# Performance work log

Hardware: AMD Instinct MI355X
Metric: run time of the kernel (lower is better)

Reference implementation:

```python
import math
import jax, jax.numpy as jnp
from jax import lax

D_MODEL = 2048
BATCH = 4
SEQ = 8192
DEPTH = 4
DEC_BATCH = 8
DEC_SEQ = 64
PAST_LEN = 4096

CHUNK = 64
N_MIXERS = 2
N_MLA = (DEPTH + 1) // 2
N_SSM = DEPTH // 2
N_HEADS = 16
QK_NOPE = 128
QK_ROPE = 64
QK_HEAD = QK_NOPE + QK_ROPE
V_HEAD = 128
Q_LORA = 512
KV_LORA = 256
ROPE_THETA = 10000.0
Q_BLOCK = 128
SSM_GROUP = 16
N_GROUPS = D_MODEL // SSM_GROUP
SSM_STATE = 64
SSM_BLOCK = CHUNK
DT_MIN = 0.001
DT_MAX = 0.1
D_FF = 5632
CONV_W = 3
EPS = 1e-6


def rms_norm(x, g):
    xf = x.astype(jnp.float32)
    y = xf * lax.rsqrt(jnp.mean(xf * xf, axis=-1, keepdims=True) + EPS)
    return (y * g.astype(jnp.float32)).astype(x.dtype)


def modulate(x, shift, scale):
    return x * (1 + scale[:, None, :]) + shift[:, None, :]


def rope(x, pos):
    half = QK_ROPE // 2
    inv = ROPE_THETA ** (-jnp.arange(half, dtype=jnp.float32) / half)
    ang = pos.astype(jnp.float32)[:, None] * inv[None, :]
    cos = jnp.cos(ang)[None, :, None, :]
    sin = jnp.sin(ang)[None, :, None, :]
    xf = x.astype(jnp.float32)
    x1, x2 = xf[..., :half], xf[..., half:]
    return jnp.concatenate([x1 * cos - x2 * sin, x1 * sin + x2 * cos], axis=-1).astype(x.dtype)


def chunk_causal_attention(q, k, v, q_pos, k_pos):
    scale = QK_HEAD ** -0.5
    k_chunk = k_pos // CHUNK

    def block(args):
        qb, pb = args
        s = jnp.einsum('bqhe,bkhe->bhqk', qb, k, preferred_element_type=jnp.float32) * scale
        allowed = k_chunk[None, :] <= (pb // CHUNK)[:, None]
        s = jnp.where(allowed[None, None], s, -jnp.inf)
        p = jax.nn.softmax(s, axis=-1).astype(v.dtype)
        return jnp.einsum('bhqk,bkhd->bqhd', p, v)

    B, Lq = q.shape[:2]
    if Lq <= Q_BLOCK:
        return block((q, q_pos))
    nb = Lq // Q_BLOCK
    qb = q.reshape(B, nb, Q_BLOCK, N_HEADS, QK_HEAD).transpose(1, 0, 2, 3, 4)
    pb = q_pos.reshape(nb, Q_BLOCK)
    o = lax.map(block, (qb, pb))
    return o.transpose(1, 0, 2, 3, 4).reshape(B, Lq, N_HEADS, V_HEAD)


def mla_keys_values(ckv, krope, w_ukv, g_kn, pos):
    B, L, _ = ckv.shape
    kv = (ckv @ w_ukv).reshape(B, L, N_HEADS, QK_NOPE + V_HEAD)
    k_nope, v = kv[..., :QK_NOPE], kv[..., QK_NOPE:]
    k_rope = jnp.broadcast_to(krope[:, :, None, :], (B, L, N_HEADS, QK_ROPE)).astype(k_nope.dtype)
    k = rms_norm(jnp.concatenate([k_nope, k_rope], axis=-1), g_kn)
    k = jnp.concatenate([k[..., :QK_NOPE], rope(k[..., QK_NOPE:], pos)], axis=-1)
    return k, v


def mla_mixer(h, past, i, prm):
    B, L, _ = h.shape
    P = 0 if past is None else past[0].shape[1]
    q_pos = P + jnp.arange(L, dtype=jnp.int32)
    q = rms_norm(h @ prm['mla_w_dq'][i], prm['mla_g_qa'][i]) @ prm['mla_w_uq'][i]
    q = rms_norm(q.reshape(B, L, N_HEADS, QK_HEAD), prm['mla_g_qn'][i])
    q = jnp.concatenate([q[..., :QK_NOPE], rope(q[..., QK_NOPE:], q_pos)], axis=-1)
    kv_a = h @ prm['mla_w_dkv'][i]
    ckv = rms_norm(kv_a[..., :KV_LORA], prm['mla_g_kva'][i])
    krope = kv_a[..., KV_LORA:]
    if past is None:
        ckv_all, krope_all = ckv, krope
    else:
        ckv_all = jnp.concatenate([past[0].astype(ckv.dtype), ckv], axis=1)
        krope_all = jnp.concatenate([past[1].astype(krope.dtype), krope], axis=1)
    k_pos = jnp.arange(P + L, dtype=jnp.int32)
    k, v = mla_keys_values(ckv_all, krope_all, prm['mla_w_ukv'][i], prm['mla_g_kn'][i], k_pos)
    o = chunk_causal_attention(q, k, v, q_pos, k_pos)
    out = o.reshape(B, L, N_HEADS * V_HEAD) @ prm['mla_w_o'][i]
    return out, ckv, krope


def linear_combine(left, right):
    a1, b1 = left
    a2, b2 = right
    return a1 * a2, a2 * b1 + b2


def s5_scan(u, h0, A_bar, B_bar, C):
    Bsz, L = u.shape[:2]
    blk = math.gcd(L, SSM_BLOCK)
    nb = L // blk
    ub = u.reshape(Bsz, nb, blk, N_GROUPS, SSM_GROUP).transpose(1, 0, 2, 3, 4)
    a = jnp.broadcast_to(A_bar[None, None], (1, blk, N_GROUPS, SSM_STATE))

    def step(h, u_blk):
        bu = jnp.einsum('blgp,gnp->blgn', u_blk.astype(jnp.complex64), B_bar)
        a_cum, x = lax.associative_scan(linear_combine, (a, bu), axis=1)
        x = x + a_cum * h[:, None]
        y = jnp.einsum('blgn,gpn->blgp', x, C).real
        return x[:, -1], y

    h_last, y = lax.scan(step, h0, ub)
    y = y.transpose(1, 0, 2, 3, 4).reshape(Bsz, L, N_GROUPS * SSM_GROUP)
    return y, h_last


def s5_mixer(h, past, i, prm):
    B, L, _ = h.shape
    A = lax.complex(prm['s5_a_re'][i].astype(jnp.float32), prm['s5_a_im'][i].astype(jnp.float32))
    dt = jnp.exp(prm['s5_log_dt'][i].astype(jnp.float32))[:, None]
    A_bar = jnp.exp(A * dt)
    Bc = lax.complex(prm['s5_b_re'][i].astype(jnp.float32), prm['s5_b_im'][i].astype(jnp.float32))
    B_bar = ((A_bar - 1) / A)[..., None] * Bc
    C = lax.complex(prm['s5_c_re'][i].astype(jnp.float32), prm['s5_c_im'][i].astype(jnp.float32))
    if past is None:
        h0 = jnp.zeros((B, N_GROUPS, SSM_STATE), jnp.complex64)
    else:
        h0 = lax.complex(past[0].astype(jnp.float32), past[1].astype(jnp.float32))
    u = h.astype(jnp.float32)
    y, h_last = s5_scan(u.reshape(B, L, N_GROUPS, SSM_GROUP), h0, A_bar, B_bar, C)
    y = y + prm['s5_d'][i].astype(jnp.float32) * u
    z = jax.nn.gelu(y).astype(h.dtype)
    out = (z @ prm['s5_w_glu'][i]) * jax.nn.sigmoid(z @ prm['s5_w_gate'][i])
    return out, h_last.real.astype(h.dtype), h_last.imag.astype(h.dtype)


def conv_ffn(h, past, l, prm):
    B, L, _ = h.shape
    g = h @ prm['ffn_w_gate'][l]
    if past is None:
        past = jnp.zeros((B, CONV_W - 1, D_FF), g.dtype)
    gp = jnp.concatenate([past.astype(g.dtype), g], axis=1)
    w = prm['ffn_conv_w'][l]
    gc = prm['ffn_conv_b'][l] + w[0] * gp[:, 0:L]
    for k in range(1, CONV_W):
        gc = gc + w[k] * gp[:, k:k + L]
    out = (jax.nn.silu(gc) * (h @ prm['ffn_w_up'][l])) @ prm['ffn_w_down'][l]
    return out, gp[:, L:]


def run_layer(l, x, c, mix_past, conv_past, prm):
    mod = jax.nn.silu(c) @ prm['w_mod'][l] + prm['b_mod'][l]
    sh_m, sc_m, gt_m, sh_f, sc_f, gt_f = jnp.split(mod, 6, axis=-1)
    h = modulate(rms_norm(x, prm['g_norm_mix'][l]), sh_m, sc_m)
    i = l // N_MIXERS
    if l % N_MIXERS == 0:
        out, s1, s2 = mla_mixer(h, mix_past, i, prm)
    else:
        out, s1, s2 = s5_mixer(h, mix_past, i, prm)
    x = x + gt_m[:, None, :] * out
    h = modulate(rms_norm(x, prm['g_norm_ffn'][l]), sh_f, sc_f)
    out, conv_new = conv_ffn(h, conv_past, l, prm)
    x = x + gt_f[:, None, :] * out
    return x, s1, s2, conv_new


def setup_inputs(seed: int = 0) -> dict:
    key = jax.random.key(seed)
    ks = iter(jax.random.split(key, 48))

    def nrm(shape, scale):
        return jax.random.normal(next(ks), shape, jnp.float32) * scale

    def gain(shape):
        return 1.0 + nrm(shape, 0.02)

    n_idx = jnp.arange(SSM_STATE, dtype=jnp.float32)
    inp = {}
    inp['x_prompt'] = nrm((BATCH, SEQ, D_MODEL), 1.0)
    inp['x_sample'] = nrm((DEC_BATCH, DEC_SEQ, D_MODEL), 1.0)
    inp['cache_mla_ckv'] = nrm((N_MLA, DEC_BATCH, PAST_LEN, KV_LORA), 1.0)
    inp['cache_mla_krope'] = nrm((N_MLA, DEC_BATCH, PAST_LEN, QK_ROPE), 1.0)
    inp['state_s5_re'] = nrm((N_SSM, DEC_BATCH, N_GROUPS, SSM_STATE), 0.1)
    inp['state_s5_im'] = nrm((N_SSM, DEC_BATCH, N_GROUPS, SSM_STATE), 0.1)
    inp['cache_ffn_conv'] = nrm((DEPTH, DEC_BATCH, CONV_W - 1, D_FF), 1.0)
    inp['c_prompt'] = nrm((BATCH, D_MODEL), 1.0)
    inp['c_sample'] = nrm((DEC_BATCH, D_MODEL), 1.0)
    inp['w_mod'] = nrm((DEPTH, D_MODEL, 6 * D_MODEL), 0.5 * D_MODEL ** -0.5)
    inp['b_mod'] = nrm((DEPTH, 6 * D_MODEL), 0.01)
    inp['g_norm_mix'] = gain((DEPTH, D_MODEL))
    inp['g_norm_ffn'] = gain((DEPTH, D_MODEL))
    inp['mla_w_dq'] = nrm((N_MLA, D_MODEL, Q_LORA), D_MODEL ** -0.5)
    inp['mla_g_qa'] = gain((N_MLA, Q_LORA))
    inp['mla_w_uq'] = nrm((N_MLA, Q_LORA, N_HEADS * QK_HEAD), Q_LORA ** -0.5)
    inp['mla_g_qn'] = gain((N_MLA, QK_HEAD))
    inp['mla_w_dkv'] = nrm((N_MLA, D_MODEL, KV_LORA + QK_ROPE), D_MODEL ** -0.5)
    inp['mla_g_kva'] = gain((N_MLA, KV_LORA))
    inp['mla_w_ukv'] = nrm((N_MLA, KV_LORA, N_HEADS * (QK_NOPE + V_HEAD)), KV_LORA ** -0.5)
    inp['mla_g_kn'] = gain((N_MLA, QK_HEAD))
    inp['mla_w_o'] = nrm((N_MLA, N_HEADS * V_HEAD, D_MODEL), (N_HEADS * V_HEAD) ** -0.5)
    inp['s5_a_re'] = -0.5 - jnp.abs(nrm((N_SSM, N_GROUPS, SSM_STATE), 0.01))
    inp['s5_a_im'] = math.pi * n_idx + nrm((N_SSM, N_GROUPS, SSM_STATE), 0.01)
    inp['s5_log_dt'] = jax.random.uniform(next(ks), (N_SSM, N_GROUPS), jnp.float32, math.log(DT_MIN), math.log(DT_MAX))
    inp['s5_b_re'] = nrm((N_SSM, N_GROUPS, SSM_STATE, SSM_GROUP), (2 * SSM_GROUP) ** -0.5)
    inp['s5_b_im'] = nrm((N_SSM, N_GROUPS, SSM_STATE, SSM_GROUP), (2 * SSM_GROUP) ** -0.5)
    inp['s5_c_re'] = nrm((N_SSM, N_GROUPS, SSM_GROUP, SSM_STATE), (2 * SSM_STATE) ** -0.5)
    inp['s5_c_im'] = nrm((N_SSM, N_GROUPS, SSM_GROUP, SSM_STATE), (2 * SSM_STATE) ** -0.5)
    inp['s5_d'] = nrm((N_SSM, D_MODEL), 1.0)
    inp['s5_w_glu'] = nrm((N_SSM, D_MODEL, D_MODEL), D_MODEL ** -0.5)
    inp['s5_w_gate'] = nrm((N_SSM, D_MODEL, D_MODEL), D_MODEL ** -0.5)
    inp['ffn_w_gate'] = nrm((DEPTH, D_MODEL, D_FF), D_MODEL ** -0.5)
    inp['ffn_w_up'] = nrm((DEPTH, D_MODEL, D_FF), D_MODEL ** -0.5)
    inp['ffn_conv_w'] = nrm((DEPTH, CONV_W, D_FF), CONV_W ** -0.5)
    inp['ffn_conv_b'] = nrm((DEPTH, D_FF), 0.01)
    inp['ffn_w_down'] = nrm((DEPTH, D_FF, D_MODEL), D_FF ** -0.5)
    return inp


# ... rest of the reference not shown
```

## Files before the change

kernel.hip:

```cpp
#include <hip/hip_runtime.h>
#include <cstdio>
#include <cstdint>

#ifndef MK_PER_PHASE
#define MK_PER_PHASE 0
#endif

#define LAS __attribute__((address_space(3)))
#define GAS __attribute__((address_space(1)))
typedef unsigned short bf16_t;
typedef short bf16x8 __attribute__((ext_vector_type(8)));
typedef short s16x4 __attribute__((ext_vector_type(4)));
typedef float f32x4 __attribute__((ext_vector_type(4)));
typedef float f32x2 __attribute__((ext_vector_type(2)));
typedef float f32x16 __attribute__((ext_vector_type(16)));
typedef unsigned u32x4 __attribute__((ext_vector_type(4)));
typedef unsigned u32x2 __attribute__((ext_vector_type(2)));

constexpr int DM = 2048, NPROMPT = 32768, NTOK = 33280, SEQ = 8192, DSEQ = 64, PAST = 4096, SKV = 4160, NKV = 66048, DFF = 5632;
constexpr int NH = 16, DQK = 192, QLORA = 512, KVLORA = 256;
constexpr int NSLOT = 12;
constexpr int NWAVES = 8;
constexpr float EPS = 1e-6f;
constexpr int NGRP = 128, NSUB = 2304;

constexpr size_t O_Y = 0, O_CKVP = 68157440, O_KRP = 84934656, O_CKVS = 89128960, O_KRS = 89391104, O_REP = 89456640, O_IMP = 89522176,
                 O_RES = 89587712, O_IMS = 89718784, O_CONVP = 89849856, O_CONVS = 90030080, O_END = 90390528;

constexpr size_t MiB = 1u << 20;
constexpr size_t WS_CTL = 0, CTL_ZERO_BYTES = 1 * MiB, WS_ZGATE = 128 * 1024;
constexpr size_t WS_MOD = 1 * MiB;
constexpr size_t WS_A16 = 4 * MiB;
constexpr size_t WS_KRSS = 5 * MiB;
constexpr size_t WS_ROPE = 6 * MiB;
constexpr size_t WS_W = 8 * MiB;
constexpr size_t WSZ_DQKV = 4 * MiB, WSZ_UQ = 3 * MiB, WSZ_UKV = 2 * MiB, WSZ_WO = 8 * MiB, WSZ_MLA = 17 * MiB;
constexpr size_t WS_MLA = WS_W;
constexpr size_t WSZ_GG = 16 * MiB, WSZ_BTY = 24 * MiB, WSZ_BTX = 16 * MiB, WSZ_S5 = 56 * MiB;
constexpr size_t WS_S5 = WS_MLA + 2 * WSZ_MLA;
constexpr size_t WSZ_FF1 = 22 * MiB, WSZ_FFN = 66 * MiB;
constexpr size_t WS_FFN = WS_S5 + 2 * WSZ_S5;
constexpr size_t WS_H = WS_FFN + 4 * WSZ_FFN;
constexpr size_t WS_XB = WS_H + 130 * MiB;
constexpr size_t WS_BIG = WS_XB + 130 * MiB;
constexpr size_t OY_QA = 0;
constexpr size_t OY_CKV = 33 * MiB;
constexpr size_t OY_STATQ = 100 * MiB;
constexpr size_t OY_RSTDQ = 102 * MiB;
constexpr size_t OY_R = 66 * MiB;
constexpr size_t WS_Q = WS_BIG;
constexpr size_t WS_KB = WS_Q + 195 * MiB;
constexpr size_t WS_QKVA = WS_KB;
constexpr size_t WS_G = WS_BIG;
constexpr size_t WS_HID = WS_BIG + 358 * MiB;
constexpr size_t WS_PART = WS_BIG + 716 * MiB;
constexpr size_t WS_PGU = WS_BIG + 764 * MiB;
constexpr size_t WS_UP = WS_BIG;
constexpr size_t WS_XLOC = WS_BIG + 216 * MiB;
constexpr size_t WS_END = WS_KB + 645 * MiB;
static_assert(WS_END <= 1536 * MiB, "workspace map");
static_assert(WS_HID + 358 * MiB <= WS_PART && WS_PART + 48 * MiB <= WS_PGU && WS_PGU + 48 * MiB <= WS_END && WS_XLOC + 144 * MiB <= WS_PART, "aliases");

constexpr int RING_BYTES = 131072;
constexpr int MISC_OFF = RING_BYTES;
constexpr int PAR_OFF = RING_BYTES + 1024 + 4096;
constexpr int LDS_BYTES = RING_BYTES + 1024 + 4096 + 2048;

#define RLX_AGENT __ATOMIC_RELAXED, __HIP_MEMORY_SCOPE_AGENT
#define LDS_WAIT() asm volatile("s_waitcnt lgkmcnt(0)" ::: "memory")
#define VM_WAIT() asm volatile("s_waitcnt vmcnt(0)" ::: "memory")

__device__ __forceinline__ unsigned cvt_pk_bf16(float lo, float hi) { unsigned r; asm volatile("v_cvt_pk_bf16_f32 %0, %1, %2" : "=v"(r) : "v"(lo), "v"(hi)); return r; }
__device__ __forceinline__ float bf_lo(unsigned w) { return __uint_as_float(w << 16); }
__device__ __forceinline__ float bf_hi(unsigned w) { return __uint_as_float(w & 0xffff0000u); }
__device__ __forceinline__ float bf1(bf16_t b) { return __uint_as_float(((unsigned)b) << 16); }
__device__ __forceinline__ float shx(float v, int m, int lane) { return __int_as_float(__builtin_amdgcn_ds_bpermute((lane ^ m) << 2, __float_as_int(v))); }
__device__ __forceinline__ float wave_sum(float v, int lane) {
#pragma unroll
    for (int o = 1; o < 64; o <<= 1) v += shx(v, o, lane);
    return v;
}
__device__ __forceinline__ float sum16(float v, int lane) {
#pragma unroll
    for (int o = 1; o < 16; o <<= 1) v += shx(v, o, lane);
    return v;
}
__device__ __forceinline__ int slot_of_row(int r) { return r < NPROMPT ? (r >> 13) : 4 + ((r - NPROMPT) >> 6); }
__device__ __forceinline__ float fast_sigmoid(float x) { return __builtin_amdgcn_rcpf(1.0f + __builtin_amdgcn_exp2f(-1.4426950408889634f * x)); }

#ifndef GEMM_SP2
#define GEMM_SP2 true
#endif
namespace pg8 {
constexpr int BM = 256, BK = 64, HALF = 128, HTB = HALF * BK * 2, STAGE_BYTES = 8 * HTB, NXCD = 8, WGM = 8;
__host__ __device__ __forceinline__ int lds_byte(int r, int c) { const int st = (r >> 4) * 2 + (c >> 5), rr = r & 15, cc = c & 31, ob = rr * 64 + cc * 2; return st * 1024 + (ob ^ (((ob >> 9) & 1) << 5)); }
__host__ __device__ __forceinline__ void stage_rc(int b, int& R, int& C) { const int st = b / 1024, sb = b % 1024, swz = sb ^ (((sb >> 9) & 1) << 5); R = (st >> 1) * 16 + swz / 64; C = (st & 1) * 32 + (swz % 64) / 2; }
__host__ __device__ __forceinline__ int perm32(int rho) { const int n = rho >> 4, i = rho & 15; return 8 * (i >> 2) + 4 * n + (i & 3); }

struct Unit { int pm, pn, ks; size_t koff; };
struct Gemm { const bf16_t* A; const bf16_t* Bt; int lda, ldb, K; size_t ksA, ksB, tsA, tsB; };
__device__ __forceinline__ Gemm gemm_rm(const bf16_t* A, const bf16_t* Bt, int lda, int ldb, int K) { return Gemm{A, Bt, lda, ldb, K, 128, 128, (size_t)512 * lda, (size_t)512 * ldb}; }
__device__ __forceinline__ size_t tiled_off(int row, int col, int nkt) { return (((size_t)(row >> 8) * nkt + (col >> 6)) * 256 + (row & 255)) * 64 + (col & 63); }

struct StaticOrder {
    int nM, nN, nwg, G, c, pnskip = 1 << 30, pnoff = 0;
    __device__ void init(int nM_, int nN_, int G_, int c_) { nM = nM_; nN = nN_; nwg = nM * nN; G = G_; c = c_; }
    __device__ bool next(int i, Unit& u) const {
        const long L = (long)i * G + c; if (L >= nwg) return false;
        int wgid = (int)L; { const int q = nwg / NXCD, r = nwg % NXCD, xcd = wgid % NXCD, off = wgid / NXCD; wgid = (xcd < r ? xcd * (q + 1) : r * (q + 1) + (xcd - r) * q) + off; }
        const int nig = WGM * nN, gid = wgid / nig, fm = gid * WGM, gsz = (nM - fm) < WGM ? (nM - fm) : WGM;
        u.pm = fm + ((wgid % nig) % gsz); { const int p_ = (wgid % nig) / gsz; u.pn = p_ + pnoff + (p_ >= pnskip ? 1 : 0); } u.ks = 0; u.koff = 0; return true;
    }
};
struct SplitOrder {
    int c, nN, nsplit; size_t kbytes;
    __device__ bool next(int i, Unit& u) const { if (i > 0 || c >= 2 * nN * nsplit) return false; const int ks = c % nsplit, t = c / nsplit; u.pm = 128 + t / nN; u.pn = t % nN; u.ks = ks; u.koff = ks * kbytes; return true; }
};
struct GroupOrder {
    int G, c;
    __device__ bool next(int i, Unit& u) const { const int L = i * G + c; if (L >= NGRP * 9) return false; const int g = L < NGRP * 8 ? L >> 3 : L - NGRP * 8, p = L < NGRP * 8 ? (L & 7) : 8;
        u.pm = 9 * g + p; u.pn = g; u.ks = 0; u.koff = 0; return true; }
};

template <class Epi, class Sched, bool ALIGN_EPI, bool SP2 = GEMM_SP2>
__device__ __forceinline__ void gemm_phase(LAS unsigned char* lds, const Gemm g, const Sched& S, const Epi& E, const int tid) {
    const int wid = __builtin_amdgcn_readfirstlane(tid >> 6), lane = tid & 63, wr = wid >> 2, wc = wid & 3, fr = lane & 15, fq = lane >> 4;
    const int K = g.K, nt = K / BK;
    unsigned voffA[2], voffB[2];
#pragma unroll
    for (int i = 0; i < 2; ++i) { int R, C; stage_rc(tid * 16 + i * 8192, R, C); const int Rb = Epi::PERM ? ((R & ~31) + perm32(R & 31)) : R;
        const int Ra = Epi::PERMA ? ((R & ~63) + ((R & 15) << 2) + ((R >> 4) & 3)) : R;
        voffA[i] = (unsigned)(Ra * g.lda + C) * 2u; voffB[i] = (unsigned)(Rb * g.ldb + C) * 2u; }
    const size_t kstepA = g.ksA, kstepB = g.ksB;
    const size_t hstepA = (size_t)HALF * g.lda * 2, hstepB = (size_t)HALF * g.ldb * 2;
    const size_t tstepA = g.tsA, tstepB = g.tsB;
    const unsigned ldsw = (unsigned)wid * 1024u;
    const int aoff = lds_byte(wr * 64 + fr, fq * 8), boff = lds_byte(wc * 32 + fr, fq * 8);
#define PG8_SA(b, h) (((b) * 2 + (h)) * HTB)
#define PG8_SB(b, h) ((4 + (b) * 2 + (h)) * HTB)
#define PG8_STAGE(bufoff, gbase, voff) do { _Pragma("unroll") for (int _i = 0; _i < 2; ++_i) \
        __builtin_amdgcn_global_load_lds((const unsigned*)((const char*)(gbase) + (voff)[_i]), (LAS unsigned*)(lds + (bufoff) + ldsw + _i * 8192), 16, 0, 0); } while (0)
#define PG8_LDA(dst, b, h) do { _Pragma("unroll") for (int m = 0; m < 4; ++m) _Pragma("unroll") for (int k = 0; k < 2; ++k) dst[m][k] = *(const LAS bf16x8*)(lds + PG8_SA(b, h) + aoff + m * 2048 + k * 1024); } while (0)
#define PG8_LDB(dst, b, h) do { _Pragma("unroll") for (int n = 0; n < 2; ++n) _Pragma("unroll") for (int k = 0; k < 2; ++k) dst[n][k] = *(const LAS bf16x8*)(lds + PG8_SB(b, h) + boff + n * 2048 + k * 1024); } while (0)
#define PG8_MMA(ai, bj, At, Bt) do { __builtin_amdgcn_s_setprio(1); _Pragma("unroll") for (int m = 0; m < 4; ++m) _Pragma("unroll") for (int n = 0; n < 2; ++n) _Pragma("unroll") for (int k = 0; k < 2; ++k) \
        acc[ai][bj][m][n] = __builtin_amdgcn_mfma_f32_16x16x32_bf16(Bt[n][k], At[m][k], acc[ai][bj][m][n], 0, 0, 0); __builtin_amdgcn_s_setprio(0); } while (0)
#define PG8_WAIT_V(n) asm volatile("s_waitcnt vmcnt(" #n ")" ::: "memory")
#define PG8_WAIT_L(n) asm volatile("s_waitcnt lgkmcnt(" #n ")" ::: "memory")
#define PG8_WAIT_VP(n) do { if constexpr (Epi::NPRE == 0) { PG8_WAIT_V(n); } else { static_assert(Epi::NPRE == 1 && n == 8, "counts"); if (pf) PG8_WAIT_V(9); else PG8_WAIT_V(8); } } while (0)
#define PG8_BAR __builtin_amdgcn_s_barrier()
#define PG8_SCHED __builtin_amdgcn_sched_barrier(0)
    Unit cur, nxt; int ui = 0;
    if (!S.next(0, cur)) return;
    f32x4 acc[2][2][4][2];
#pragma unroll
    for (int a = 0; a < 2; ++a)
#pragma unroll
        for (int b = 0; b < 2; ++b)
#pragma unroll
            for (int m = 0; m < 4; ++m)
#pragma unroll
                for (int n = 0; n < 2; ++n) acc[a][b][m][n] = (f32x4){0.f, 0.f, 0.f, 0.f};
    bf16x8 At[4][2], B0[2][2], B1[2][2];
    const char* cA = (const char*)g.A + (size_t)cur.pm * tstepA + cur.koff; const char* cB = (const char*)g.Bt + (size_t)cur.pn * tstepB + cur.koff;
    if constexpr (SP2) {
    PG8_STAGE(PG8_SB(0, 0), cB, voffB); PG8_STAGE(PG8_SB(0, 1), cB + hstepB, voffB); PG8_STAGE(PG8_SA(0, 0), cA, voffA); PG8_STAGE(PG8_SA(0, 1), cA + hstepA, voffA);
    if (wr == 1) PG8_BAR;
    PG8_WAIT_V(2); PG8_BAR;
    PG8_STAGE(PG8_SB(1, 0), cB + kstepB, voffB); PG8_STAGE(PG8_SA(1, 0), cA + kstepA, voffA); PG8_STAGE(PG8_SB(1, 1), cB + hstepB + kstepB, voffB);
    PG8_WAIT_V(6); PG8_BAR;
    } else {
    PG8_STAGE(PG8_SB(0, 0), cB, voffB); PG8_STAGE(PG8_SA(0, 0), cA, voffA); PG8_STAGE(PG8_SB(0, 1), cB + hstepB, voffB); PG8_STAGE(PG8_SA(0, 1), cA + hstepA, voffA);
    if (wr == 1) PG8_BAR;
    PG8_WAIT_V(4); PG8_BAR;
    PG8_STAGE(PG8_SB(1, 0), cB + kstepB, voffB); PG8_STAGE(PG8_SA(1, 0), cA + kstepA, voffA); PG8_STAGE(PG8_SB(1, 1), cB + hstepB + kstepB, voffB);
    PG8_WAIT_V(6); PG8_BAR;
    }
    for (;;) {
        const bool has_next = S.next(ui + 1, nxt);
        const char* nA = has_next ? (const char*)g.A + (size_t)nxt.pm * tstepA + nxt.koff : cA; const char* nB = has_next ? (const char*)g.Bt + (size_t)nxt.pn * tstepB + nxt.koff : cB;
#pragma unroll 1
        for (int t = 0; t < nt; t += 2) {
            const bool last = (t == nt - 2);
            const char* a1 = cA + (size_t)(t + 1) * kstepA;
            const char* a2 = last ? nA : cA + (size_t)(t + 2) * kstepA; const char* b2 = last ? nB : cB + (size_t)(t + 2) * kstepB;
            const char* a3 = a2 + kstepA; const char* b3 = b2 + kstepB;
            const bool pf = Epi::NPRE > 0 && (t == nt - 4);
            if constexpr (Epi::NPRE > 0) { if (pf) E.prefetch(lds, cur, wid, lane); }
            if constexpr (SP2) {
            PG8_LDB(B0, 0, 0); PG8_LDB(B1, 0, 1); PG8_SCHED; PG8_LDA(At, 0, 0); PG8_STAGE(PG8_SA(1, 1), a1 + hstepA, voffA);
            PG8_WAIT_VP(8); PG8_WAIT_L(0); PG8_BAR; PG8_MMA(0, 0, At, B0); PG8_MMA(0, 1, At, B1); PG8_BAR; PG8_SCHED;
            PG8_LDA(At, 0, 1); PG8_STAGE(PG8_SB(0, 0), b2, voffB); PG8_STAGE(PG8_SB(0, 1), b2 + hstepB, voffB); PG8_STAGE(PG8_SA(0, 0), a2, voffA);
            PG8_WAIT_VP(8); PG8_WAIT_L(0); PG8_BAR; PG8_MMA(1, 0, At, B0); PG8_MMA(1, 1, At, B1); PG8_BAR; PG8_SCHED;
            PG8_LDB(B0, 1, 0); PG8_LDB(B1, 1, 1); PG8_SCHED; PG8_LDA(At, 1, 0); PG8_STAGE(PG8_SA(0, 1), a2 + hstepA, voffA);
            PG8_WAIT_VP(8); PG8_WAIT_L(0); PG8_BAR; PG8_MMA(0, 0, At, B0); PG8_MMA(0, 1, At, B1); PG8_BAR; PG8_SCHED;
// ... 991 lines not shown
                            if (lane < 16) *(f32x4*)(out + O_KRS + ((size_t)(li * 8 + b) * DSEQ + t) * 64 + 4 * lane) = v[3]; }
                        if (!pr) { u32x2 w; w.x = cvt_pk_bf16(ck.x, ck.y); w.y = cvt_pk_bf16(ck.z, ck.w); *(u32x2*)(CKV + (size_t)kvrow * KVLORA + 4 * lane) = w; }
                        kr = v[3];
                    } else {
                        const int c2 = it - NTOK, b = c2 >> 12, p = c2 & (PAST - 1); kvrow = NPROMPT + b * SKV + p; pos = p;
                        const f32x4 ck = *(const f32x4*)(args.in[I_CCKV] + ((size_t)(li * 8 + b) * PAST + p) * KVLORA + 4 * lane);
                        u32x2 w; w.x = cvt_pk_bf16(ck.x, ck.y); w.y = cvt_pk_bf16(ck.z, ck.w); *(u32x2*)(CKV + (size_t)kvrow * KVLORA + 4 * lane) = w;
                        if (lane < 16) kr = *(const f32x4*)(args.in[I_CKR] + ((size_t)(li * 8 + b) * PAST + p) * 64 + 4 * lane);
                    }
                    float ssk = (lane < 16) ? (kr.x * kr.x + kr.y * kr.y) + (kr.z * kr.z + kr.w * kr.w) : 0.f;
                    ssk = sum16(ssk, lane);
                    const f32x4 gr = (lane < 16) ? *(const f32x4*)(gkn + 128 + 4 * lane) : (f32x4){0.f, 0.f, 0.f, 0.f};
                    const f32x4 kg = kr * gr;
                    f32x4 other; other.x = shx(kg.x, 8, lane); other.y = shx(kg.y, 8, lane); other.z = shx(kg.z, 8, lane); other.w = shx(kg.w, 8, lane);
                    if (lane < 16) {
                        const int jb = 4 * (lane & 7); f32x4 o;
#pragma unroll
                        for (int e = 0; e < 4; ++e) { const f32x2 cs = *(const f32x2*)(ROPE + ((size_t)pos * 32 + jb + e) * 2); const float c = cs.x, s = cs.y;
                            o[e] = (lane < 8) ? kg[e] * c - other[e] * s : other[e] * s + kg[e] * c; }
                        *(f32x4*)(Rr + (size_t)kvrow * 64 + 4 * lane) = o;
                        if (lane == 0) KRSS[kvrow] = ssk;
                    }
                }
            }
#endif
            PH_END
            PH_BEGIN
#ifndef NO_A3
            { pg8::Gemm g = pg8::gemm_rm(QA, (const bf16_t*)(wb + WSZ_DQKV), QLORA, QLORA, QLORA); pg8::StaticOrder S; S.init(NTOK / 256, 12, G, bx); pg8::EpiBf16 E{Qb, 3072, RSTDQ};
              pg8::gemm_phase<pg8::EpiBf16, pg8::StaticOrder, true>(lds, g, S, E, tid); }
            { pg8::Gemm g = pg8::gemm_rm(CKV, (const bf16_t*)(wb + WSZ_DQKV + WSZ_UQ), KVLORA, KVLORA, KVLORA); pg8::StaticOrder S; S.init(NKV / 256, 16, G, (G % 8 == 0 && G > 64) ? (bx + 32) % G : bx);     pg8::EpiKV E{KB, KRSS, Rr, args.in[I_GKN] + li * DQK, (LAS float*)(lds + MISC_OFF + 1024)};
              pg8::gemm_phase<pg8::EpiKV, pg8::StaticOrder, true>(lds, g, S, E, tid); }
#endif
            PH_END
            PH_BEGIN
#ifndef NO_A5
            {
                bool fx_ok;
                { float gq = 0.f, gk = 0.f;
                  for (int e = lane; e < DQK; e += 64) { gq = fmaxf(gq, fabsf(args.in[I_GQN][li * DQK + e])); gk = fmaxf(gk, fabsf(args.in[I_GKN][li * DQK + e])); }
#pragma unroll
                  for (int o_ = 1; o_ < 64; o_ <<= 1) { gq = fmaxf(gq, shx(gq, o_, lane)); gk = fmaxf(gk, shx(gk, o_, lane)); }
                  fx_ok = __builtin_amdgcn_readfirstlane(__float_as_int(gq * gk * (1.4427f * 13.8564f * 1.03f))) < __float_as_int(60.0f); }
                const int nun = ((vcu & 1) == 0) ? 9 : 8;
                for (int un = 0; un < nun; ++un) {
                    const bf16_t* q_; const bf16_t* k_; const bf16_t* v_; bf16_t* o_; int NT_, NTr_, nv_, wq_, pos0_, rev_;
                    if (un < 8) { const int x = vcu >> 5, i = vcu & 31; const int bh = x * 8 + (un >> 1) * 2 + (un & 1), b = bh >> 4, h = bh & 15; const int qb = (un & 1) == 0 ? i : ((un >> 1) < 2 ? 31 - (i ^ 1) : 31 - i);     const size_t qrow = (size_t)b * SEQ + 256 * qb;
                        q_ = Qb + qrow * 3072 + h * DQK; k_ = KB + (size_t)b * SEQ * 5120 + h * 320; v_ = k_ + 192; o_ = Hb + qrow * DM + h * 128;
                        NT_ = 4 * (qb + 1); NTr_ = NT_; nv_ = 4 * qb + (wave >> 1) + 1; wq_ = wave; pos0_ = 256 * qb; rev_ = un & 1; }
                    else { const int su = vcu >> 1, b = su >> 4, h = su & 15; const size_t qrow = NPROMPT + (size_t)b * DSEQ, kvr = NPROMPT + (size_t)b * SKV;
                        q_ = Qb + qrow * 3072 + h * DQK; k_ = KB + kvr * 5120 + h * 320; v_ = k_ + 192; o_ = Hb + qrow * DM + h * 128;
                        NT_ = 66; NTr_ = 65; nv_ = wave < 2 ? 65 : 0; wq_ = wave & 1; pos0_ = PAST; rev_ = 0; }
                    if (fx_ok) att::attn_unit<true>(q_, k_, v_, o_, NT_, NTr_, nv_, wq_, rev_, (LAS char*)lds, tid, args.in[I_GQN] + li * DQK, ROPE, pos0_);
                    else att::attn_unit<false>(q_, k_, v_, o_, NT_, NTr_, nv_, wq_, rev_, (LAS char*)lds, tid, args.in[I_GQN] + li * DQK, ROPE, pos0_);
                }
            }
#endif
            PH_END
            PH_BEGIN
#ifndef NO_A6
            { pg8::Gemm g = pg8::gemm_rm(Hb, (const bf16_t*)(wb + WSZ_DQKV + WSZ_UQ + WSZ_UKV), DM, DM, DM); pg8::StaticOrder S; S.init(128, 8, G, bx); pg8::EpiResid E{args.in[I_XP], out, XBs, modl + 4096, (l == 0) ? 1 : 0, 0};
              pg8::gemm_phase<pg8::EpiResid, pg8::StaticOrder, true>(lds, g, S, E, tid); }
            { pg8::Gemm g = pg8::gemm_rm(Hb, (const bf16_t*)(wb + WSZ_DQKV + WSZ_UQ + WSZ_UKV), DM, DM, 512); pg8::SplitOrder S{bx, 8, 4, (size_t)1024}; pg8::EpiPartial E{PART, DM};
              pg8::gemm_phase<pg8::EpiPartial, pg8::SplitOrder, true>(lds, g, S, E, tid); }
#endif
            PH_END
        } else {
#undef wb
#define wb (ws + WS_S5 + li * WSZ_S5)
            PH_BEGIN
#ifndef NO_S0
            NORM_ROWS(false, false, args.in[I_GMIX] + l * DM, 0, 2048, 1, 11, PREV_GATE_F, 0);
#endif
            PH_END
            PH_BEGIN
#ifndef NO_S1
            { pg8::Gemm g = pg8::gemm_rm(UP, (const bf16_t*)(wb + WSZ_GG + WSZ_BTY), 384, 256, 256); pg8::GroupOrder S{G, bx}; pg8::EpiXloc E{XLOC};
              pg8::gemm_phase<pg8::EpiXloc, pg8::GroupOrder, true>(lds, g, S, E, tid); }
#endif
            PH_END
            PH_BEGIN
#ifndef NO_S2
            {
                for (int it = gw; it < NSLOT * NGRP; it += NGW) {
                    const int slot = it >> 7, g = it & 127, n = lane;
                    const float ar = A16[((li * NGRP + g) * 64 + n) * 2], ai = A16[((li * NGRP + g) * 64 + n) * 2 + 1];
                    float xr = 0.f, xi = 0.f; int c0, nc;
                    if (slot < 4) { c0 = slot * 512; nc = 512; }
                    else { const int b = slot - 4; c0 = 2048 + 4 * b; nc = 4; xr = args.in[I_SRE][((size_t)(li * 8 + b) * NGRP + g) * 64 + n]; xi = args.in[I_SIM][((size_t)(li * 8 + b) * NGRP + g) * 64 + n]; }
                    const bf16_t* xl = XLOC + ((size_t)g * NSUB + c0) * 128; bf16_t* up = UP + ((size_t)g * NSUB + c0) * 384 + 256;
#define S2_STEP(LR, LI, Q) do { const unsigned pk = cvt_pk_bf16(xr, xi); up[(size_t)(c + (Q)) * 384 + n] = (bf16_t)(pk & 0xffffu); up[(size_t)(c + (Q)) * 384 + 64 + n] = (bf16_t)(pk >> 16); \
                            const float nr = ar * xr - ai * xi + (LR), ni = ar * xi + ai * xr + (LI); xr = nr; xi = ni; } while (0)
                    if (nc == 4) { const int c = 0; float lr[4], lim[4];
#pragma unroll
                        for (int q = 0; q < 4; ++q) { lr[q] = bf_lo((unsigned)xl[(size_t)q * 128 + n]); lim[q] = bf_lo((unsigned)xl[(size_t)q * 128 + 64 + n]); }
#pragma unroll
                        for (int q = 0; q < 4; ++q) S2_STEP(lr[q], lim[q], q);
                    } else {
                        float lr[16], lim[16];
#pragma unroll
                        for (int q = 0; q < 16; ++q) { lr[q] = bf_lo((unsigned)xl[(size_t)q * 128 + n]); lim[q] = bf_lo((unsigned)xl[(size_t)q * 128 + 64 + n]); }
                        for (int c = 0; c < nc; c += 16) {
                            float nr_[16], ni_[16]; const int cn = c + 16 < nc ? c + 16 : c;
#pragma unroll
                            for (int q = 0; q < 16; ++q) { nr_[q] = bf_lo((unsigned)xl[(size_t)(cn + q) * 128 + n]); ni_[q] = bf_lo((unsigned)xl[(size_t)(cn + q) * 128 + 64 + n]); }
#pragma unroll
                            for (int q = 0; q < 16; ++q) S2_STEP(lr[q], lim[q], q);
#pragma unroll
                            for (int q = 0; q < 16; ++q) { lr[q] = nr_[q]; lim[q] = ni_[q]; }
                        }
                    }
#undef S2_STEP
                    if (slot < 4) { out[O_REP + ((size_t)(li * 4 + slot) * NGRP + g) * 64 + n] = xr; out[O_IMP + ((size_t)(li * 4 + slot) * NGRP + g) * 64 + n] = xi; }
                    else { out[O_RES + ((size_t)(li * 8 + slot - 4) * NGRP + g) * 64 + n] = xr; out[O_IMS + ((size_t)(li * 8 + slot - 4) * NGRP + g) * 64 + n] = xi; }
                }
            }
#endif
            PH_END
            PH_BEGIN
#ifndef NO_S3
            { pg8::Gemm g = pg8::gemm_rm(UP, (const bf16_t*)(wb + WSZ_GG), 384, 384, 384); pg8::GroupOrder S{G, bx}; pg8::EpiY E{UP, Hb, args.in[I_SD] + li * DM};
              pg8::gemm_phase<pg8::EpiY, pg8::GroupOrder, true>(lds, g, S, E, tid); }
#endif
            PH_END
            PH_BEGIN
#ifndef NO_S4
            { pg8::Gemm g = pg8::gemm_rm(Hb, (const bf16_t*)wb, DM, DM, DM); pg8::StaticOrder S; S.init(128, 16, G, bx); pg8::EpiGlu E{XBs, modl + 4096};
              pg8::gemm_phase<pg8::EpiGlu, pg8::StaticOrder, true>(lds, g, S, E, tid); }
            { pg8::Gemm g = pg8::gemm_rm(Hb, (const bf16_t*)wb, DM, DM, 512); pg8::SplitOrder S{bx, 16, 4, (size_t)1024}; pg8::EpiPartial E{PART, 4096};
              pg8::gemm_phase<pg8::EpiPartial, pg8::SplitOrder, true>(lds, g, S, E, tid); }
#endif
            PH_END
        }
        {
#undef wb
#define wb (ws + WS_FFN + l * WSZ_FFN)
            PH_BEGIN
#ifndef NO_F0
            NORM_ROWS(false, l == 0, args.in[I_GFFN] + l * DM, 6144, 8192, 0, 4, modl + 4096, (l & 1));
#endif
            PH_END
            PH_BEGIN
#ifndef NO_F1
            { pg8::Gemm g = pg8::gemm_rm(Hb, (const bf16_t*)wb, DM, DM, DM); pg8::StaticOrder S; S.init(128, 44, G, bx);
              pg8::EpiFfn E{HID, args.in[I_FCW] + (size_t)l * 3 * DFF, args.in[I_FCB] + (size_t)l * DFF, out + O_CONVP + (size_t)l * 4 * 2 * DFF, GBND, DEFC, DEFU, (LAS float*)(lds + MISC_OFF + 1024)};
              pg8::gemm_phase<pg8::EpiFfn, pg8::StaticOrder, true>(lds, g, S, E, tid); }
            { pg8::Gemm g = pg8::gemm_rm(Hb, (const bf16_t*)wb, DM, DM, 1024); pg8::SplitOrder S{bx, 44, 2, (size_t)2048}; pg8::EpiPartial E{PGU, 2 * DFF};
              pg8::gemm_phase<pg8::EpiPartial, pg8::SplitOrder, true>(lds, g, S, E, tid); }
#endif
            PH_END
            PH_BEGIN
#ifndef NO_F2
            for (int it = gw; it < 512 * 22; it += NGW) { const int r = it / 22, c = (it - r * 22) * 256 + 4 * lane; const int b = r >> 6, t = r & 63;
                const float* cwp = args.in[I_FCW] + (size_t)l * 3 * DFF + c; const f32x4 w0 = *(const f32x4*)cwp, w1 = *(const f32x4*)(cwp + DFF), w2 = *(const f32x4*)(cwp + 2 * DFF), cbv = *(const f32x4*)(args.in[I_FCB] + (size_t)l * DFF + c);
                const float* pg = PGU + (size_t)r * (2 * DFF) + (c >> 7) * 256 + (c & 127); const size_t ps = (size_t)512 * 2 * DFF;
                const float* cc = args.in[I_CCONV] + ((size_t)(l * 8 + b) * 2) * DFF + c;
                const f32x4 g2 = *(const f32x4*)pg + *(const f32x4*)(pg + ps);
                const f32x4 g1 = t >= 1 ? *(const f32x4*)(pg - 2 * DFF) + *(const f32x4*)(pg - 2 * DFF + ps) : *(const f32x4*)(cc + DFF);
                const f32x4 g0 = t >= 2 ? *(const f32x4*)(pg - 4 * DFF) + *(const f32x4*)(pg - 4 * DFF + ps) : *(const f32x4*)(cc + (t == 1 ? DFF : 0));
                const f32x4 uu = *(const f32x4*)(pg + 128) + *(const f32x4*)(pg + 128 + ps);
                f32x4 h;
#pragma unroll
                for (int e = 0; e < 4; ++e) { const float gc = cbv[e] + w0[e] * g0[e] + w1[e] * g1[e] + w2[e] * g2[e]; h[e] = -1.4426950408889634f * (gc * fast_sigmoid(gc) * uu[e]); }
                u32x2 w; w.x = cvt_pk_bf16(h[0], h[1]); w.y = cvt_pk_bf16(h[2], h[3]);
                *(u32x2*)(HID + pg8::tiled_off(NPROMPT + r, c, DFF / 64)) = w;
                if (t >= DSEQ - 2) *(f32x4*)(out + O_CONVS + ((size_t)(l * 8 + b) * 2 + (t - (DSEQ - 2))) * DFF + c) = g2; }
            for (int it = gw * 64 + lane; it < 128 * 2 * (DFF / 4); it += NGW * 64) { const int pm = it / (2 * (DFF / 4)), rem = it - pm * (2 * (DFF / 4)), rr = rem / (DFF / 4), c = (rem - rr * (DFF / 4)) * 4;
                if ((pm & 31) == 0) continue;
                const float* cwp = args.in[I_FCW] + (size_t)l * 3 * DFF + c; const f32x4 w0 = *(const f32x4*)cwp, w1 = *(const f32x4*)(cwp + DFF);
                const f32x4 p254 = *(const f32x4*)(GBND + (size_t)((pm - 1) * 2) * DFF + c), p255 = *(const f32x4*)(GBND + (size_t)((pm - 1) * 2 + 1) * DFF + c);
                const f32x4 cp = *(const f32x4*)(DEFC + (size_t)(pm * 2 + rr) * DFF + c), uu = *(const f32x4*)(DEFU + (size_t)(pm * 2 + rr) * DFF + c);
                f32x4 h;
#pragma unroll
                for (int e = 0; e < 4; ++e) { const float gc = rr == 0 ? cp[e] + -1.4426950408889634f * (w0[e] * p254[e] + w1[e] * p255[e]) : cp[e] + -1.4426950408889634f * (w0[e] * p255[e]); h[e] = gc * __builtin_amdgcn_rcpf(1.0f + __builtin_amdgcn_exp2f(gc)) * uu[e]; }
                u32x2 w; w.x = cvt_pk_bf16(h[0], h[1]); w.y = cvt_pk_bf16(h[2], h[3]);
                *(u32x2*)(HID + pg8::tiled_off(pm * 256 + rr, c, DFF / 64)) = w; }
#endif
            PH_END
            PH_BEGIN
#ifndef NO_F3
            { pg8::Gemm g{HID, (const bf16_t*)(wb + 2 * WSZ_FF1), 64, 64, DFF, 32768, 32768, (size_t)88 * 32768, (size_t)88 * 32768};
              pg8::StaticOrder S; S.init(128, 8, G, bx); pg8::EpiResid E{args.in[I_XP], out, XBs, modl + 10240, 0, (l == 3) ? 1 : 0};
              pg8::gemm_phase<pg8::EpiResid, pg8::StaticOrder, true>(lds, g, S, E, tid); }
            { pg8::Gemm g{HID, (const bf16_t*)(wb + 2 * WSZ_FF1), 64, 64, 512, 32768, 32768, (size_t)88 * 32768, (size_t)88 * 32768};
              pg8::SplitOrder S{bx, 8, 11, (size_t)8 * 32768}; pg8::EpiPartial E{PART, DM};
              pg8::gemm_phase<pg8::EpiPartial, pg8::SplitOrder, true>(lds, g, S, E, tid); }
#endif
            PH_END
        }
    }
    PH_BEGIN
    if (gw < 512) { const int row = NPROMPT + gw; const int slot = 4 + (gw >> 6); const float* pg = MOD + (size_t)(3 * NSLOT + slot) * 12288 + 10240;
        f32x4 sp[8];
#pragma unroll
        for (int j = 0; j < 8; ++j) sp[j] = (f32x4){0.f, 0.f, 0.f, 0.f};
        for (int ks = 0; ks < 11; ++ks) {
#pragma unroll
            for (int j = 0; j < 8; ++j) sp[j] += *(const f32x4*)(PART + ((size_t)ks * 512 + gw) * DM + 4 * lane + 256 * j); }
#pragma unroll
        for (int j = 0; j < 8; ++j) { const u32x2 xw = *(const u32x2*)(XBs + (size_t)row * DM + 4 * lane + 256 * j); const f32x4 xv = (f32x4){bf_lo(xw.x), bf_hi(xw.x), bf_lo(xw.y), bf_hi(xw.y)};
            *(f32x4*)(out + (size_t)row * DM + 4 * lane + 256 * j) = xv + *(const f32x4*)(pg + 4 * lane + 256 * j) * sp[j]; } }
    PH_END
#undef wb
#undef PH_BEGIN
#undef PH_END
}

constexpr int NPHASES = 1 + 2 * (6 + 4) + 2 * (5 + 4) + 1;

extern "C" void kernel_launch(void* const* d_in, const int* in_sizes, int n_in, void* d_out, int out_size, void* d_ws, size_t ws_size, hipStream_t stream) {
    static int grid = 0;
    if (grid == 0) {
        if (n_in != 37 || (size_t)out_size != O_END || ws_size < WS_END) { fprintf(stderr, "kernel_launch: unexpected shapes (n_in %d out %d ws %zu)\n", n_in, out_size, ws_size); grid = -1; return; }
        int dev = 0, cus = 0, per_cu = 0;
        if (hipGetDevice(&dev) != hipSuccess || hipDeviceGetAttribute(&cus, hipDeviceAttributeMultiprocessorCount, dev) != hipSuccess) { grid = -1; return; }
        if (hipFuncSetAttribute((const void*)fwd_kernel, hipFuncAttributeMaxDynamicSharedMemorySize, LDS_BYTES) != hipSuccess) { fprintf(stderr, "kernel_launch: hipFuncSetAttribute failed\n"); grid = -1; return; }
        if (hipOccupancyMaxActiveBlocksPerMultiprocessor(&per_cu, (const void*)fwd_kernel, NWAVES * 64, LDS_BYTES) != hipSuccess || per_cu < 1) { fprintf(stderr, "kernel_launch: occupancy query says %d\n", per_cu); }
        (void)hipGetLastError();
        grid = cus;
    }
    if (grid < 0) return;
    (void)hipMemsetAsync((char*)d_ws + WS_CTL, 0, CTL_ZERO_BYTES, stream);
    Args a{};
    for (int i = 0; i < 37; ++i) a.in[i] = (const float*)d_in[i];
    a.out = (float*)d_out; a.ws = (unsigned char*)d_ws;
#if MK_PER_PHASE
    for (int p = 0; p < NPHASES; ++p) { a.ph_lo = p; a.ph_hi = p + 1; hipLaunchKernelGGL(fwd_kernel, dim3(grid), dim3(NWAVES * 64), LDS_BYTES, stream, a); }
#else
    a.ph_lo = 0; a.ph_hi = NPHASES;
    hipLaunchKernelGGL(fwd_kernel, dim3(grid), dim3(NWAVES * 64), LDS_BYTES, stream, a);
#endif
    const hipError_t le = hipPeekAtLastError();
    if (le != hipSuccess) fprintf(stderr, "kernel_launch: launch failed: %s\n", hipGetErrorName(le));
}
```

Before: 14.59 ms.

## Split S5 prompt scan across four waves with LDS carry combine; permute FFN-down tile order

When the grid has 256 workgroups, the S5 scan for each prompt chunk of 512 steps is divided among four waves of 128 steps each. Every wave first scans its segment from a zero state, then the end states are exchanged through LDS and each wave seeds its true carry using A^128. After that the wave rescans its segment to write outputs, so the critical path is shorter at the cost of a second pass over the inputs. The decode slots get their own waves, and the FFN-down GEMM XORs the M-tile index with 8 to change which tiles each workgroup runs first.

Result: no change. 14.57 ms (-0.1%).

```diff
diff --git a/kernel.hip b/kernel.hip
--- a/kernel.hip
+++ b/kernel.hip
@@ -103,13 +103,13 @@
 __device__ __forceinline__ size_t tiled_off(int row, int col, int nkt) { return (((size_t)(row >> 8) * nkt + (col >> 6)) * 256 + (row & 255)) * 64 + (col & 63); }
 
 struct StaticOrder {
-    int nM, nN, nwg, G, c, pnskip = 1 << 30, pnoff = 0;
+    int nM, nN, nwg, G, c, pnskip = 1 << 30, pnoff = 0, pmx = 0;
     __device__ void init(int nM_, int nN_, int G_, int c_) { nM = nM_; nN = nN_; nwg = nM * nN; G = G_; c = c_; }
     __device__ bool next(int i, Unit& u) const {
         const long L = (long)i * G + c; if (L >= nwg) return false;
         int wgid = (int)L; { const int q = nwg / NXCD, r = nwg % NXCD, xcd = wgid % NXCD, off = wgid / NXCD; wgid = (xcd < r ? xcd * (q + 1) : r * (q + 1) + (xcd - r) * q) + off; }
         const int nig = WGM * nN, gid = wgid / nig, fm = gid * WGM, gsz = (nM - fm) < WGM ? (nM - fm) : WGM;
-        u.pm = fm + ((wgid % nig) % gsz); { const int p_ = (wgid % nig) / gsz; u.pn = p_ + pnoff + (p_ >= pnskip ? 1 : 0); } u.ks = 0; u.koff = 0; return true;
+        u.pm = (fm + ((wgid % nig) % gsz)) ^ pmx; { const int p_ = (wgid % nig) / gsz; u.pn = p_ + pnoff + (p_ >= pnskip ? 1 : 0); } u.ks = 0; u.koff = 0; return true;
     }
 };
 struct SplitOrder {
@@ -1267,6 +1267,50 @@
             PH_BEGIN
 #ifndef NO_S2
             {
+                if (G == 256) {
+                    { const int L = vcu * 2 + (wave >> 2), sg = wave & 3, slot = L >> 7, g = L & 127, n = lane;
+                      const float ar = A16[((li * NGRP + g) * 64 + n) * 2], ai = A16[((li * NGRP + g) * 64 + n) * 2 + 1];
+                      const int c0 = slot * 512 + sg * 128;
+                      const bf16_t* xl = XLOC + ((size_t)g * NSUB + c0) * 128; bf16_t* up = UP + ((size_t)g * NSUB + c0) * 384 + 256;
+                      float xr = 0.f, xi = 0.f;
+#define S2_LD(DR, DI, C0) do { _Pragma("unroll") for (int q = 0; q < 16; ++q) { DR[q] = bf_lo((unsigned)xl[(size_t)((C0) + q) * 128 + n]); DI[q] = bf_lo((unsigned)xl[(size_t)((C0) + q) * 128 + 64 + n]); } } while (0)
+#define S2_ADV(LR, LI) do { const float nr = ar * xr - ai * xi + (LR), ni = ar * xi + ai * xr + (LI); xr = nr; xi = ni; } while (0)
+                      { float lr[16], lim[16]; S2_LD(lr, lim, 0);
+                        for (int c = 0; c < 128; c += 16) { float nr_[16], ni_[16]; const int cn = c + 16 < 128 ? c + 16 : c; S2_LD(nr_, ni_, cn);
+#pragma unroll
+                            for (int q = 0; q < 16; ++q) S2_ADV(lr[q], lim[q]);
+#pragma unroll
+                            for (int q = 0; q < 16; ++q) { lr[q] = nr_[q]; lim[q] = ni_[q]; } } }
+                      LAS float* ex = (LAS float*)lds + (wave >> 2) * 512;
+                      ex[sg * 128 + n] = xr; ex[sg * 128 + 64 + n] = xi;
+                      __syncthreads();
+                      float pr_ = ar, pi_ = ai;
+#pragma unroll
+                      for (int z = 0; z < 7; ++z) { const float r2 = pr_ * pr_ - pi_ * pi_, i2 = 2.0f * pr_ * pi_; pr_ = r2; pi_ = i2; }
+                      xr = 0.f; xi = 0.f;
+                      for (int s2 = 0; s2 < sg; ++s2) { const float er = ex[s2 * 128 + n], ei = ex[s2 * 128 + 64 + n]; const float nr = pr_ * xr - pi_ * xi + er, ni = pr_ * xi + pi_ * xr + ei; xr = nr; xi = ni; }
+                      { float lr[16], lim[16]; S2_LD(lr, lim, 0);
+                        for (int c = 0; c < 128; c += 16) { float nr_[16], ni_[16]; const int cn = c + 16 < 128 ? c + 16 : c; S2_LD(nr_, ni_, cn);
+#pragma unroll
+                            for (int q = 0; q < 16; ++q) { const unsigned pk = cvt_pk_bf16(xr, xi); up[(size_t)(c + q) * 384 + n] = (bf16_t)(pk & 0xffffu); up[(size_t)(c + q) * 384 + 64 + n] = (bf16_t)(pk >> 16); S2_ADV(lr[q], lim[q]); }
+#pragma unroll
+                            for (int q = 0; q < 16; ++q) { lr[q] = nr_[q]; lim[q] = ni_[q]; } } }
+                      if (sg == 3) { out[O_REP + ((size_t)(li * 4 + slot) * NGRP + g) * 64 + n] = xr; out[O_IMP + ((size_t)(li * 4 + slot) * NGRP + g) * 64 + n] = xi; }
+                    }
+                    if (wave < 4) { const int it = 4 * NGRP + vcu * 4 + wave; const int slot = it >> 7, g = it & 127, n = lane, b = slot - 4;
+                      const float ar = A16[((li * NGRP + g) * 64 + n) * 2], ai = A16[((li * NGRP + g) * 64 + n) * 2 + 1];
+                      float xr = args.in[I_SRE][((size_t)(li * 8 + b) * NGRP + g) * 64 + n], xi = args.in[I_SIM][((size_t)(li * 8 + b) * NGRP + g) * 64 + n];
+                      const int c0 = 2048 + 4 * b;
+                      const bf16_t* xl = XLOC + ((size_t)g * NSUB + c0) * 128; bf16_t* up = UP + ((size_t)g * NSUB + c0) * 384 + 256;
+                      float lr[4], lim[4];
+#pragma unroll
+                      for (int q = 0; q < 4; ++q) { lr[q] = bf_lo((unsigned)xl[(size_t)q * 128 + n]); lim[q] = bf_lo((unsigned)xl[(size_t)q * 128 + 64 + n]); }
+#pragma unroll
+                      for (int q = 0; q < 4; ++q) { const unsigned pk = cvt_pk_bf16(xr, xi); up[(size_t)q * 384 + n] = (bf16_t)(pk & 0xffffu); up[(size_t)q * 384 + 64 + n] = (bf16_t)(pk >> 16); S2_ADV(lr[q], lim[q]); }
+                      out[O_RES + ((size_t)(li * 8 + b) * NGRP + g) * 64 + n] = xr; out[O_IMS + ((size_t)(li * 8 + b) * NGRP + g) * 64 + n] = xi; }
+#undef S2_LD
+#undef S2_ADV
+                } else
                 for (int it = gw; it < NSLOT * NGRP; it += NGW) {
                     const int slot = it >> 7, g = it & 127, n = lane;
                     const float ar = A16[((li * NGRP + g) * 64 + n) * 2], ai = A16[((li * NGRP + g) * 64 + n) * 2 + 1];
@@ -1365,7 +1409,8 @@
             PH_BEGIN
 #ifndef NO_F3
             { pg8::Gemm g{HID, (const bf16_t*)(wb + 2 * WSZ_FF1), 64, 64, DFF, 32768, 32768, (size_t)88 * 32768, (size_t)88 * 32768};
-              pg8::StaticOrder S; S.init(128, 8, G, bx); pg8::EpiResid E{args.in[I_XP], out, XBs, modl + 10240, 0, (l == 3) ? 1 : 0};
+              pg8::StaticOrder S; S.init(128, 8, G, bx); S.pmx = 8;
+              pg8::EpiResid E{args.in[I_XP], out, XBs, modl + 10240, 0, (l == 3) ? 1 : 0};
               pg8::gemm_phase<pg8::EpiResid, pg8::StaticOrder, true>(lds, g, S, E, tid); }
             { pg8::Gemm g{HID, (const bf16_t*)(wb + 2 * WSZ_FF1), 64, 64, 512, 32768, 32768, (size_t)88 * 32768, (size_t)88 * 32768};
               pg8::SplitOrder S{bx, 8, 11, (size_t)8 * 32768}; pg8::EpiPartial E{PART, DM};
```
